# Kernel optimization log

Measured on AMD Instinct MI355X. Metric: run time of the kernel, lower is better.

## Reference

```python
import jax
import jax.numpy as jnp
from jax import lax
import numpy as np

D_MODEL = 1024
BATCH = 16
SEQ = 256
DEPTH = 1
DEC_BATCH = 4
DEC_SEQ = 2048

GRID_W = 64
CHUNK = 64
RET_HEADS = 4
RET_DK = 128
RET_DV = 256
DN_HEADS = 4
DN_DK = 128
DN_DV = 256
CONV_WIDTH = 3
ROPE_BASE = 10000.0
EPS = 1e-6
D_FF = (((8 * D_MODEL + 2) // 3) + 255) // 256 * 256
RET_QK = RET_HEADS * RET_DK
RET_VW = RET_HEADS * RET_DV
DN_QK = DN_HEADS * DN_DK
DN_VW = DN_HEADS * DN_DV
DN_CONV_CH = 2 * DN_QK + DN_VW
IN_WIDTHS = (RET_QK, RET_QK, RET_VW, RET_VW, DN_QK, DN_QK, DN_VW, DN_VW, 2 * DN_HEADS, 2 * DN_HEADS, D_MODEL, D_MODEL)
IN_COLS = 2 * RET_QK + 2 * RET_VW + 2 * DN_QK + 2 * DN_VW + 4 * DN_HEADS + 2 * D_MODEL


def _split_cols(t, widths):
    idx, acc = [], 0
    for w in widths[:-1]:
        acc += w
        idx.append(acc)
    return jnp.split(t, idx, axis=-1)


def _rmsnorm(x, w):
    xf = x.astype(jnp.float32)
    y = xf * lax.rsqrt(jnp.mean(xf * xf, axis=-1, keepdims=True) + EPS)
    return (y * w.astype(jnp.float32)).astype(x.dtype)


def _l2norm(x):
    xf = x.astype(jnp.float32)
    return xf * lax.rsqrt(jnp.sum(xf * xf, axis=-1, keepdims=True) + EPS)


def _flip(t):
    return t[:, ::-1]


def _to_chunks(t):
    B, L = t.shape[:2]
    t = t.reshape((B, L // CHUNK, CHUNK) + t.shape[2:])
    perm = (1, 0, 3, 2) + tuple(range(4, t.ndim))
    return jnp.transpose(t, perm)


def _from_chunks(t):
    n, B, H, C, d = t.shape
    return jnp.transpose(t, (1, 0, 3, 2, 4)).reshape(B, n * C, H, d)


def _grid_rope(L):
    rows = L // GRID_W
    row_idx = jnp.repeat(jnp.arange(rows, dtype=jnp.float32), GRID_W)
    col_idx = (jnp.arange(L) % GRID_W).astype(jnp.float32)
    n_freq = RET_DK // 4
    freqs = ROPE_BASE ** (-jnp.arange(n_freq, dtype=jnp.float32) / n_freq)
    ang = jnp.concatenate([row_idx[:, None] * freqs, col_idx[:, None] * freqs], axis=-1)
    return jnp.cos(ang), jnp.sin(ang)


def _apply_rope(x, cos, sin):
    xp = x.astype(jnp.float32).reshape(x.shape[:-1] + (x.shape[-1] // 2, 2))
    x0, x1 = xp[..., 0], xp[..., 1]
    c, s = cos[None, :, None, :], sin[None, :, None, :]
    out = jnp.stack([x0 * c - x1 * s, x0 * s + x1 * c], axis=-1)
    return out.reshape(x.shape).astype(x.dtype)


def _short_conv(x, w):
    C = x.shape[-1]
    pad = CONV_WIDTH // 2
    return lax.conv_general_dilated(x, w[:, None, :].astype(x.dtype), window_strides=(1,), padding=[(pad, pad)], dimension_numbers=('NWC', 'WIO', 'NWC'), feature_group_count=C)


def _retention_chunked(q, k, v, log_gamma, s0):
    qc, kc, vc = (_to_chunks(t.astype(jnp.float32)) for t in (q, k, v))
    pos = jnp.arange(CHUNK, dtype=jnp.float32)
    diff = pos[:, None] - pos[None, :]
    lower = diff >= 0
    lg = log_gamma.astype(jnp.float32)[:, None, None]
    intra = jnp.where(lower, jnp.exp(lg * jnp.where(lower, diff, 0.0)), 0.0)
    q_dec = jnp.exp(lg[:, :, 0] * (pos + 1.0))
    k_dec = jnp.exp(lg[:, :, 0] * (CHUNK - 1.0 - pos))
    c_dec = jnp.exp(lg[:, 0, 0] * CHUNK)

    def step(S, inp):
        qi, ki, vi = inp
        scores = jnp.einsum('bhid,bhjd->bhij', qi, ki) * intra
        o = jnp.einsum('bhij,bhjv->bhiv', scores, vi) + jnp.einsum('bhid,bhdv->bhiv', qi, S) * q_dec[..., None]
        S = S * c_dec[:, None, None] + jnp.einsum('bhjd,bhjv->bhdv', ki * k_dec[..., None], vi)
        return S, o

    S, oc = lax.scan(step, s0.astype(jnp.float32), (qc, kc, vc))
    return _from_chunks(oc), S


def _gated_delta_chunked(q, k, v, beta, log_alpha, s0):
    qc, kc, vc = (_to_chunks(t.astype(jnp.float32)) for t in (q, k, v))
    bc, ac = _to_chunks(beta.astype(jnp.float32)), _to_chunks(log_alpha.astype(jnp.float32))
    tril = jnp.tril(jnp.ones((CHUNK, CHUNK), dtype=bool))
    strict = jnp.tril(jnp.ones((CHUNK, CHUNK), dtype=bool), -1)
    eye = jnp.eye(CHUNK, dtype=jnp.float32)

    def step(S, inp):
        qi, ki, vi, bi, ai = inp
        g = jnp.cumsum(ai, axis=-1)
        decay = jnp.exp(jnp.where(tril, g[..., :, None] - g[..., None, :], -jnp.inf))
        kb = ki * bi[..., None]
        a_mat = eye + jnp.where(strict, jnp.einsum('bhid,bhjd->bhij', kb, ki) * decay, 0.0)
        u = lax.linalg.triangular_solve(a_mat, vi * bi[..., None], left_side=True, lower=True, unit_diagonal=True)
        w = lax.linalg.triangular_solve(a_mat, kb * jnp.exp(g)[..., None], left_side=True, lower=True, unit_diagonal=True)
        v_new = u - jnp.einsum('bhcd,bhdv->bhcv', w, S)
        scores = jnp.einsum('bhid,bhjd->bhij', qi, ki) * decay
        o = jnp.einsum('bhcd,bhdv->bhcv', qi * jnp.exp(g)[..., None], S) + jnp.einsum('bhij,bhjv->bhiv', scores, v_new)
        g_last = g[..., -1:]
        S = S * jnp.exp(g_last)[..., None] + jnp.einsum('bhcd,bhcv->bhdv', ki * jnp.exp(g_last - g)[..., None], v_new)
        return S, o

    S, oc = lax.scan(step, s0.astype(jnp.float32), (qc, kc, vc, bc, ac))
    return _from_chunks(oc), S


def _token_mixers(h, p, s_ret0, s_dn0, rope):
    B, L, _ = h.shape
    proj = h @ p['w_in']
    r_q, r_k, r_v, r_g, d_q, d_k, d_v, d_z, d_b, d_a, g_r, g_d = _split_cols(proj, IN_WIDTHS)

    rq = r_q.reshape(B, L, RET_HEADS, RET_DK) * (RET_DK ** -0.5)
    rk = r_k.reshape(B, L, RET_HEADS, RET_DK)
    rv = r_v.reshape(B, L, RET_HEADS, RET_DV)
    if rope is not None:
        rq = _apply_rope(rq, rope[0], rope[1])
        rk = _apply_rope(rk, rope[0], rope[1])
    log_gamma = jax.nn.log_sigmoid(p['ret_decay_logit'].astype(jnp.float32))
    o_f, sr_f = _retention_chunked(rq, rk, rv, log_gamma[0], s_ret0[:, 0])
    o_b, sr_b = _retention_chunked(_flip(rq), _flip(rk), _flip(rv), log_gamma[1], s_ret0[:, 1])
    o_r = o_f + _flip(o_b)
    mu = jnp.mean(o_r, axis=-1, keepdims=True)
    var = jnp.mean(jnp.square(o_r - mu), axis=-1, keepdims=True)
    o_r = (o_r - mu) * lax.rsqrt(var + EPS) * p['ret_gn_w'].astype(jnp.float32).reshape(RET_HEADS, RET_DV)
    y_r = (jax.nn.silu(r_g) * o_r.reshape(B, L, RET_VW).astype(h.dtype)) @ p['w_ret_o']

    qkv = jax.nn.silu(_short_conv(jnp.concatenate([d_q, d_k, d_v], axis=-1), p['conv_w']))
    dq, dk, dv = _split_cols(qkv, (DN_QK, DN_QK, DN_VW))
    dq = _l2norm(dq.reshape(B, L, DN_HEADS, DN_DK)) * (DN_DK ** -0.5)
    dk = _l2norm(dk.reshape(B, L, DN_HEADS, DN_DK))
    dv = dv.reshape(B, L, DN_HEADS, DN_DV)
    beta = jax.nn.sigmoid(d_b.astype(jnp.float32)).reshape(B, L, 2, DN_HEADS)
    log_alpha = -jnp.exp(p['dn_a_log'].astype(jnp.float32)) * jax.nn.softplus(d_a.astype(jnp.float32).reshape(B, L, 2, DN_HEADS) + p['dn_dt_bias'].astype(jnp.float32))
    od_f, sd_f = _gated_delta_chunked(dq, dk, dv, beta[:, :, 0], log_alpha[:, :, 0], s_dn0[:, 0])
    od_b, sd_b = _gated_delta_chunked(_flip(dq), _flip(dk), _flip(dv), _flip(beta[:, :, 1]), _flip(log_alpha[:, :, 1]), s_dn0[:, 1])
    o_d = od_f + _flip(od_b)
    o_d = o_d * lax.rsqrt(jnp.mean(o_d * o_d, axis=-1, keepdims=True) + EPS) * p['dn_norm_w'].astype(jnp.float32)
    o_d = o_d * jax.nn.silu(d_z.astype(jnp.float32).reshape(B, L, DN_HEADS, DN_DV))
    y_d = o_d.reshape(B, L, DN_VW).astype(h.dtype) @ p['w_dn_o']

    merged = jax.nn.sigmoid(g_r) * y_r + jax.nn.sigmoid(g_d) * y_d
    out = merged @ p['w_out']
    return out, jnp.stack([sr_f, sr_b], axis=1), jnp.stack([sd_f, sd_b], axis=1)


def _layer(x, cond, s_ret0, s_dn0, rope, p):
    mod = (jax.nn.silu(cond) @ p['w_mod'] + p['b_mod'])[:, None, :]
    sh1, sc1, g1, sh2, sc2, g2 = jnp.split(mod, 6, axis=-1)
    nw = p['norm_w']
    h = _rmsnorm(x, nw[0]) * (1 + sc1) + sh1
    m, s_ret, s_dn = _token_mixers(h, p, s_ret0, s_dn0, rope)
    x = x + g1 * _rmsnorm(m, nw[1])
    h = _rmsnorm(x, nw[2]) * (1 + sc2) + sh2
    gate, up = jnp.split(h @ p['w_ffn_in'], 2, axis=-1)
    f = (jax.nn.silu(gate) * up) @ p['w_ffn_out']
    x = x + g2 * _rmsnorm(f, nw[3])
    return x, s_ret, s_dn


def setup_inputs(seed: int = 0) -> dict:
    key = jax.random.key(seed)
    ks = jax.random.split(key, 24)
    f32 = jnp.float32

    def nrm(k, shape, scale):
        return jax.random.normal(k, shape, f32) * scale

    heads_exp = 5.0 + jnp.arange(RET_HEADS, dtype=f32)
    ret_logit0 = jnp.log(jnp.exp2(heads_exp) - 1.0)
    dt = jnp.exp(jax.random.uniform(ks[12], (DEPTH, 2, DN_HEADS), f32, np.log(1e-3), np.log(1e-1)))
    return {
        'x_prompt': nrm(ks[0], (BATCH, SEQ, D_MODEL), 1.0),
        'x_sample': nrm(ks[1], (DEC_BATCH, DEC_SEQ, D_MODEL), 1.0),
        'c': nrm(ks[2], (DEC_BATCH, D_MODEL), 1.0),
        'state_ret': nrm(ks[3], (DEC_BATCH, DEPTH, 2, RET_HEADS, RET_DK, RET_DV), 0.1),
        'state_dn': nrm(ks[4], (DEC_BATCH, DEPTH, 2, DN_HEADS, DN_DK, DN_DV), 0.1),
        'c_ctx': nrm(ks[5], (D_MODEL,), 1.0),
        'w_mod': nrm(ks[6], (DEPTH, D_MODEL, 6 * D_MODEL), 0.5 * D_MODEL ** -0.5),
        'b_mod': nrm(ks[7], (DEPTH, 6 * D_MODEL), 0.02),
        'norm_w': 1.0 + nrm(ks[8], (DEPTH, 4, D_MODEL), 0.02),
        'w_in': nrm(ks[9], (DEPTH, D_MODEL, IN_COLS), D_MODEL ** -0.5),
        'conv_w': nrm(ks[10], (DEPTH, CONV_WIDTH, DN_CONV_CH), CONV_WIDTH ** -0.5),
        'ret_decay_logit': ret_logit0 + nrm(ks[11], (DEPTH, 2, RET_HEADS), 0.1),
        'ret_gn_w': 1.0 + nrm(ks[13], (DEPTH, RET_VW), 0.02),
        'dn_a_log': jnp.log(jax.random.uniform(ks[14], (DEPTH, 2, DN_HEADS), f32, 1.0, 16.0)),
        'dn_dt_bias': dt + jnp.log(-jnp.expm1(-dt)),
        'dn_norm_w': 1.0 + nrm(ks[15], (DEPTH, DN_DV), 0.02),
        'w_ret_o': nrm(ks[16], (DEPTH, RET_VW, D_MODEL), RET_VW ** -0.5),
        'w_dn_o': nrm(ks[17], (DEPTH, DN_VW, D_MODEL), DN_VW ** -0.5),
        'w_out': nrm(ks[18], (DEPTH, D_MODEL, D_MODEL), D_MODEL ** -0.5),
        'w_ffn_in': nrm(ks[19], (DEPTH, D_MODEL, 2 * D_FF), D_MODEL ** -0.5),
        'w_ffn_out': nrm(ks[20], (DEPTH, D_FF, D_MODEL), D_FF ** -0.5),
    }


def reference(x_prompt, x_sample, c, state_ret, state_dn, c_ctx, w_mod, b_mod, norm_w, w_in, conv_w, ret_decay_logit, ret_gn_w, dn_a_log, dn_dt_bias, dn_norm_w, w_ret_o, w_dn_o, w_out, w_ffn_in, w_ffn_out):
    rope = _grid_rope(x_sample.shape[1])
    ctx_cond = c_ctx[None, :]
    n_ctx = x_prompt.shape[0]
    zero_ret = jnp.zeros((n_ctx, 2, RET_HEADS, RET_DK, RET_DV), jnp.float32)
# ... rest of the reference not shown
```

## Files before the change

kernel.hip:

```cpp
#include <hip/hip_runtime.h>
#include <hip/hip_cooperative_groups.h>
#include <cstdio>
#include <cstdint>
namespace cg = cooperative_groups;

#define LAS __attribute__((address_space(3)))
typedef unsigned short bf16_t;
typedef short bf16x8 __attribute__((ext_vector_type(8)));
typedef float f32x4 __attribute__((ext_vector_type(4)));
typedef float f32x2 __attribute__((ext_vector_type(2)));
typedef unsigned u32x4 __attribute__((ext_vector_type(4)));
typedef unsigned u32x2 __attribute__((ext_vector_type(2)));

constexpr int D = 1024, MCTX = 4096, MLAT = 8192, MTOT = 12288, LCTX = 256, LLAT = 2048, NCTX = 16, NLAT = 4;
constexpr int NH = 4, DK = 128, DV = 256, DFF = 2816, INC = 8208;
constexpr float EPS = 1e-6f;
constexpr float QSCALE = 0.08838834764831845f;
constexpr int NTHREADS = 512, NWAVES = 8;
constexpr int LDS_BYTES = 135168;
constexpr int Q_RQ = 0, Q_RK = 512, Q_RV = 1024, Q_DQ = 2048, Q_DK = 2560, Q_DV = 3072, LDQ = 4096;
constexpr int G_RG = 0, G_DZ = 1024, G_GR = 2048, G_GD = 3072, LDG = 4096;
constexpr int C_RQ = 0, C_RG = 2048, C_DQ = 3072, C_DZ = 5120, C_DB = 6144, C_GR = 6160;

constexpr size_t MiB = 1u << 20;
// ... 301 lines not shown
        PG8_LDA(At, 1, 1); PG8_STAGE(PG8_SA(1, 0), a3, voffA);
        PG8_BAR; PG8_WAIT_L(0); PG8_MMA(1, 0, At, B0); PG8_BAR; PG8_SCHED;
        PG8_STAGE(PG8_SB(1, 1), b3 + hstep, voffB);
        PG8_WAIT_V(6); PG8_BAR; PG8_MMA(1, 1, At, B1); PG8_BAR;
      }
    }
    if constexpr (ALIGN_EPI) { if (wr == 0) PG8_BAR; }
    if constexpr (!Epi::AFTER_DRAIN) { E(acc, cur, wr, wc, fr, fq); S.done(cur); }
    if (!has_next) break;
#pragma unroll
    for (int a = 0; a < 2; ++a)
#pragma unroll
      for (int b = 0; b < 2; ++b)
#pragma unroll
        for (int m = 0; m < 4; ++m)
#pragma unroll
          for (int n = 0; n < 2; ++n) acc[a][b][m][n] = (f32x4){0.f, 0.f, 0.f, 0.f};
    cur = nxt; cA = nA; cB = nB; ++ui;
    if constexpr (ALIGN_EPI) { if (wr == 1) PG8_BAR; }
  }
  PG8_WAIT_V(0);
  if constexpr (!ALIGN_EPI) { if (wr == 0) PG8_BAR; }
  PG8_BAR;
#undef PG8_SA
#undef PG8_SB
#undef PG8_STAGE
#undef PG8_LDA
#undef PG8_LDB
#undef PG8_MMA
#undef PG8_WAIT_V
#undef PG8_WAIT_L
#undef PG8_BAR
#undef PG8_SCHED
}
}

typedef float f32x16 __attribute__((ext_vector_type(16)));
typedef float f32x8 __attribute__((ext_vector_type(8)));
typedef short s16x4 __attribute__((ext_vector_type(4)));
typedef __bf16 bfx8 __attribute__((ext_vector_type(8)));
#define MFMA32(a, b, c) __builtin_amdgcn_mfma_f32_32x32x16_bf16((a), (b), (c), 0, 0, 0)
__device__ __forceinline__ bf16x8 cvt8(f32x8 t) { return __builtin_bit_cast(bf16x8, __builtin_convertvector(t, bfx8)); }
__device__ __forceinline__ bf16x8 pack8(const f32x16& x, int s) {
  const f32x8 t = {x[8 * s], x[8 * s + 1], x[8 * s + 2], x[8 * s + 3], x[8 * s + 4], x[8 * s + 5], x[8 * s + 6], x[8 * s + 7]};
  return cvt8(t);
}
__device__ __forceinline__ f32x16 zero16() { f32x16 z; for (int i = 0; i < 16; ++i) z[i] = 0.f; return z; }
__device__ __forceinline__ unsigned off_b(unsigned row, unsigned ch) { return 256u * row + 16u * (ch ^ (((row & 3u) << 2) | ((row >> 2) & 3u))); }
__device__ __forceinline__ int swap12(int p) { return ((p & 1) << 1) | (p >> 1); }
__device__ __forceinline__ bf16x8 lds_rd128(LAS unsigned char* lds, unsigned off) { return *(const LAS bf16x8*)(lds + off); }
__device__ __forceinline__ bf16x8 lds_tr2(LAS unsigned char* lds, unsigned off_lo, unsigned off_hi) {
  const s16x4 lo = __builtin_amdgcn_ds_read_tr16_b64_v4i16((LAS s16x4*)(lds + off_lo));
  const s16x4 hi = __builtin_amdgcn_ds_read_tr16_b64_v4i16((LAS s16x4*)(lds + off_hi));
  return __builtin_shufflevector(lo, hi, 0, 1, 2, 3, 4, 5, 6, 7);
}
__device__ __forceinline__ void glds16(const void* g, LAS unsigned char* l) {
  unsigned keep; const unsigned dst = __builtin_amdgcn_readfirstlane((unsigned)(size_t)l);
  asm volatile("s_mov_b32 %0, m0\n\ts_mov_b32 m0, %2\n\ts_nop 0\n\tglobal_load_lds_dwordx4 %1, off\n\ts_mov_b32 m0, %0" : "=&s"(keep) : "v"(g), "s"(dst) : "memory");
}
__device__ __forceinline__ unsigned rowfrag_off(int lane, int mt, int ks) { return off_b(32 * mt + (lane & 31), 2 * ks + (lane >> 5)); }
__device__ __forceinline__ unsigned vtr_off(int lane, int cb, int ks, int sec) {
  const int g = lane >> 4, i = lane & 15, hh = g >> 1, half16 = g & 1, qq = i >> 2, p = i & 3;
  const int row = 16 * ks + 4 * hh + 8 * sec + qq, col = cb + 16 * half16 + 4 * p;
  return off_b(row, col >> 3) + (col & 7) * 2;
}
__device__ __forceinline__ unsigned ktr_off(int lane, int mt, int ks, int sec) {
  const int g = lane >> 4, i = lane & 15, hh = g >> 1, half16 = g & 1, qq = i >> 2, p = i & 3;
  const int row = 16 * ks + 4 * hh + 8 * sec + qq, col = 32 * mt + 16 * half16 + 4 * swap12(p);
  return off_b(row, col >> 3) + (col & 7) * 2;
}
__device__ __forceinline__ int crow(int reg, int h) { return (reg & 3) + 8 * (reg >> 2) + 4 * h; }
__device__ __forceinline__ int srow(int reg, int h) { return 16 * (reg >> 3) + 8 * h + 4 * ((reg >> 2) & 1) + (reg & 3); }
__device__ __forceinline__ void rowscale(f32x16& a, const LAS float* vec, int h, float sgn) {
#pragma unroll
  for (int g4 = 0; g4 < 4; ++g4) { const f32x4 s = *(const LAS f32x4*)(vec + 8 * g4 + 4 * h);
    a[4 * g4] *= s.x * sgn; a[4 * g4 + 1] *= s.y * sgn; a[4 * g4 + 2] *= s.z * sgn; a[4 * g4 + 3] *= s.w * sgn; }
}
__device__ __forceinline__ void stage_img_piece(const unsigned char* src, size_t pitch, LAS unsigned char* img, int pc, int lane) {
  const unsigned row = 4 * pc + (lane >> 4), chp = lane & 15, ch = chp ^ (((row & 3u) << 2) | ((row >> 2) & 3u));
  glds16(src + (size_t)row * pitch + ch * 16, img + 1024 * pc);
}
constexpr int SC_BUF = 66560, SC_Q = 0, SC_K = 16384, SC_M = 32768, SC_V = 50176, SC_VEC = 2 * SC_BUF;
constexpr int DN_BLOB = 17408, RT_BLOB = 8192;
__device__ __forceinline__ void scan_stage(LAS unsigned char* lds, int buf, int type, int dir, int h, int gc, const bf16_t* QKV, const bf16_t* KBUF,
                                           const unsigned char* MATS_RT, const unsigned char* MATS_DN, int half, int w, int lane) {
  const size_t row0 = (size_t)gc * 64;
  const unsigned char* rowp = (const unsigned char*)(QKV + row0 * LDQ);
  const unsigned char* qsrc = rowp + (type ? Q_DQ + h * DK : Q_RQ + h * DK) * 2;
  const unsigned char* ksrc = rowp + (type ? Q_DK + h * DK : Q_RK + h * DK) * 2; size_t kpitch = LDQ * 2;
  if (!type && dir) { ksrc = (const unsigned char*)(KBUF + row0 * 512 + h * DK); kpitch = 1024; }
  const unsigned char* vsrc = rowp + (type ? Q_DV + h * DV : Q_RV + h * DV) * 2 + half * 256;
  LAS unsigned char* B = lds + buf * SC_BUF;
#pragma unroll
  for (int i = 0; i < 2; ++i) { const int pc = w + 8 * i;
    stage_img_piece(qsrc, LDQ * 2, B + SC_Q, pc, lane); stage_img_piece(ksrc, kpitch, B + SC_K, pc, lane);
    stage_img_piece(vsrc, LDQ * 2, B + SC_V, pc, lane); }
  const unsigned char* blob = type ? MATS_DN + (size_t)((gc * 4 + h) * 2 + dir) * DN_BLOB : MATS_RT + (size_t)((gc * 4 + h) * 2 + dir) * RT_BLOB;
  const int np = type ? 17 : 8;
  for (int pc = w; pc < np; pc += 8) glds16(blob + pc * 1024 + lane * 16, B + SC_M + pc * 1024);
}

__device__ __forceinline__ void transpose_item(const float* W, int ldw, int K, int src_col0, bf16_t* WT, int dst_row0, int k0, LAS float* scr, int lane) {
#pragma unroll 8
  for (int i = 0; i < 32; ++i) { const int kk = 2 * i + (lane >> 5); scr[kk * 33 + (lane & 31)] = W[(size_t)(k0 + kk) * ldw + src_col0 + (lane & 31)]; }
  asm volatile("s_waitcnt lgkmcnt(0)" ::: "memory");
  const int c = lane & 7;
#pragma unroll
  for (int j = 0; j < 4; ++j) { const int n = (lane >> 3) + 8 * j; const LAS float* s = scr + (8 * c) * 33 + n;
    u32x4 o; o.x = pk2(s[0 * 33], s[1 * 33]); o.y = pk2(s[2 * 33], s[3 * 33]); o.z = pk2(s[4 * 33], s[5 * 33]); o.w = pk2(s[6 * 33], s[7 * 33]);
    *(u32x4*)(WT + (size_t)(dst_row0 + n) * K + k0 + 8 * c) = o; }
  asm volatile("s_waitcnt lgkmcnt(0)" ::: "memory");
}

template <class ColMap> __device__ __forceinline__ void transpose_matrix(const float* W, int ldw, int K, int N, bf16_t* WT, ColMap cm, LAS float* scr, int gw, int ngw, int lane) {
  const int nblk = N / 32, items = (K / 64) * nblk;
  for (int it = gw; it < items; it += ngw) { const int kb = it / nblk, nb = it % nblk; transpose_item(W, ldw, K, cm(32 * nb), WT, 32 * nb, 64 * kb, scr, lane); }
}

__global__ void __launch_bounds__(NTHREADS) fwd_megakernel(Params p) {
  extern __shared__ __attribute__((aligned(16))) unsigned char lds_raw[];
  LAS unsigned char* lds = (LAS unsigned char*)lds_raw;
  cg::grid_group grid = cg::this_grid();
  volatile LAS unsigned* bar_st = (volatile LAS unsigned*)(lds + LDS_BYTES - 64);
  if (threadIdx.x < 2) bar_st[threadIdx.x] = 0u;
  __syncthreads();
  const XcdBarrier xbar = xcd_barrier_post((unsigned*)(p.ws + WS_BAR), bar_st);
  if (p.ws == nullptr) grid.sync();
#define GRID_BARRIER() xcd_barrier(xbar, wave)
  const int wave = __builtin_amdgcn_readfirstlane(threadIdx.x >> 6);
#define PHASE_TID() int lane_p = lane_id(); asm volatile("" : "+v"(lane_p)); const int lane = lane_p, tid = (wave << 6) | lane; (void)tid;
  const int G = gridDim.x, bid = blockIdx.x;
  const int gw = bid * NWAVES + wave, ngw = G * NWAVES;
  unsigned char* ws = p.ws;
  float* MOD = (float*)(ws + WS_MOD);
  f32x2* ROPE = (f32x2*)(ws + WS_ROPE);
  float* BA = (float*)(ws + WS_BA);
  float* DECLG = (float*)(ws + WS_MOD + 122880);
  bf16_t* WQKV = (bf16_t*)(ws + WS_WQKV); bf16_t* WGATE = (bf16_t*)(ws + WS_WGATE);
  bf16_t* WRO = (bf16_t*)(ws + WS_WRO); bf16_t* WDO = (bf16_t*)(ws + WS_WDO); bf16_t* WOUT = (bf16_t*)(ws + WS_WOUT);
  bf16_t* HB = (bf16_t*)(ws + WS_H);
  bf16_t* QKV = (bf16_t*)(ws + WS_QKV);
  bf16_t* KBUF = (bf16_t*)(ws + WS_KB); bf16_t* HALO = (bf16_t*)(ws + WS_HALO);
  unsigned char* MATS_RT = ws + WS_MATS_RT; unsigned char* MATS_DN = ws + WS_MATS_DN;
  unsigned char* LSCR = ws + WS_O; constexpr int LSCR_STRIDE = 16896;
  bf16_t* ODF = (bf16_t*)(ws + WS_O); bf16_t* ODB = ODF + (size_t)MTOT * D;
  bf16_t* ORF = (bf16_t*)p.out; bf16_t* ORB = ORF + (size_t)MTOT * D;
  float* NS_RET = p.out + (size_t)MTOT * D; float* NS_DN = NS_RET + (size_t)NCTX * 2 * NH * DK * DV;

  {
    PHASE_TID();
    LAS float* scr = (LAS float*)(lds + wave * 16384);
    transpose_matrix(p.in[I_WIN], INC, D, 4096, WQKV, [](int n) { return n < 2048 ? n : n + 1024; }, scr, gw, ngw, lane);
    transpose_matrix(p.in[I_WIN], INC, D, 4096, WGATE, [](int n) { return n < 1024 ? C_RG + n : (n < 2048 ? C_DZ + (n - 1024) : C_GR + (n - 2048)); }, scr, gw, ngw, lane);
    transpose_matrix(p.in[I_WRO], D, D, D, WRO, [](int n) { return n; }, scr, gw, ngw, lane);
    transpose_matrix(p.in[I_WDO], D, D, D, WDO, [](int n) { return n; }, scr, gw, ngw, lane);
    transpose_matrix(p.in[I_WOUT], D, D, D, WOUT, [](int n) { return n; }, scr, gw, ngw, lane);
    {
      __syncthreads();
      LAS float* scond = (LAS float*)lds;
      LAS float* red = scond + 5 * D;
      for (int i = tid; i < 5 * D; i += NTHREADS) { const int c = i >> 10, k = i & 1023; scond[i] = siluf(c == 0 ? p.in[I_CCTX][k] : p.in[I_C][(c - 1) * D + k]); }
      __syncthreads();
      for (int it = bid; it < 6 * D / 32; it += G) {
        const int col = it * 32 + (lane & 31), rpar = lane >> 5;
        float acc[5] = {0.f, 0.f, 0.f, 0.f, 0.f};
        const float* wm = p.in[I_WMOD] + (size_t)(128 * wave + rpar) * 6 * D + col;
#pragma unroll 16
        for (int i = 0; i < 64; ++i) { const float wv = wm[(size_t)(2 * i) * 6 * D]; const int k = 128 * wave + 2 * i + rpar;
#pragma unroll
          for (int c = 0; c < 5; ++c) acc[c] += scond[c * D + k] * wv; }
#pragma unroll
        for (int c = 0; c < 5; ++c) { acc[c] += __shfl_xor(acc[c], 32); if (lane < 32) red[(wave * 5 + c) * 32 + lane] = acc[c]; }
        __syncthreads();
        if (tid < 160) { const int c = tid >> 5, n = tid & 31; float s = 0.f;
#pragma unroll
          for (int ww = 0; ww < 8; ++ww) s += red[(ww * 5 + c) * 32 + n];
          MOD[c * 6 * D + it * 32 + n] = s + p.in[I_BMOD][it * 32 + n]; }
        __syncthreads();
      }
    }
    for (int i = bid * NTHREADS + tid; i < LLAT * 64; i += G * NTHREADS) { const int l = i >> 6, pr = i & 63;
      const float freq = powf(10000.f, -(float)(pr & 31) / 32.f); const float ang = (pr < 32 ? (float)(l >> 6) : (float)(l & 63)) * freq;
// ... 195 lines not shown
        *(bf16x8*)(blob_rt + (fi * 64 + lp) * 16) = cvt8(pf); *(bf16x8*)(blob_rt + RT_BLOB + (fi * 64 + lp) * 16) = cvt8(pb);
        *(bf16x8*)(blob_dn + 8192 + (fi * 64 + lp) * 16) = cvt8(df); *(bf16x8*)(blob_dn + DN_BLOB + 8192 + (fi * 64 + lp) * 16) = cvt8(db);
        const LAS float* m3 = (const LAS float*)(lds + PM_KKD);
        float* lf = (float*)(LSCR + (size_t)((gc * 4 + h) * 2) * LSCR_STRIDE); float* lb = (float*)(LSCR + (size_t)((gc * 4 + h) * 2 + 1) * LSCR_STRIDE);
#pragma unroll
        for (int n = 0; n < 8; ++n) { const int e = tid + 512 * n, i = e >> 6, j = e & 63; const float kk = m3[i * 68 + j];
          lf[e] = j < i ? vecs[i] * kk * __expf(vecs[128 + i] - vecs[128 + j]) : 0.f;
          lb[e] = j > i ? vecs[64 + i] * kk * __expf(vecs[192 + i] - vecs[192 + j]) : 0.f; }
        if (tid < 64) { lf[4096 + tid] = vecs[tid]; lb[4096 + tid] = vecs[64 + tid]; }
        if (tid < 64) { const float gf = vecs[128 + tid], gb = vecs[192 + tid], glf = vecs[256], glb = vecs[257];
          float* vf = (float*)(blob_dn + 16384); float* vb = (float*)(blob_dn + DN_BLOB + 16384);
          vf[tid] = __expf(gf); vf[64 + tid] = __expf(glf - gf); vb[tid] = __expf(gb); vb[64 + tid] = __expf(glb - gb);
          if (tid == 0) { vf[128] = __expf(glf); vb[128] = __expf(glb); } }
      }
    }
  }
  GRID_BARRIER();

  {
    PHASE_TID();
    LAS unsigned short* tl = (LAS unsigned short*)(lds + wave * 16384);
    for (int it = gw; it < 1536; it += ngw) {
      int lane_o = lane_id(); asm volatile("" : "+v"(lane_o));
      const int ln = lane_o; const bool flip = it & 1; const int cl = flip ? 63 - ln : ln;
      const float* Lm = (const float*)(LSCR + (size_t)it * LSCR_STRIDE);
      float T[64], Lr[64];
#pragma unroll
      for (int i = 0; i < 64; ++i) Lr[i] = Lm[(flip ? 63 - i : i) * 64 + cl];
      const float bc = Lm[4096 + cl];
      __builtin_amdgcn_sched_barrier(0);
#pragma unroll
      for (int i = 0; i < 64; ++i) {
        const float lrow = Lr[i];
        float t0 = (ln == i) ? 1.f : 0.f, t1 = 0.f;
#pragma unroll
        for (int j = 0; j < i; ++j) { const float lj = __int_as_float(__builtin_amdgcn_readlane(__float_as_int(lrow), j)); if (j & 1) t1 -= lj * T[j]; else t0 -= lj * T[j]; }
        T[i] = t0 + t1;
        __builtin_amdgcn_sched_barrier(0);
      }
#pragma unroll
      for (int i = 0; i < 64; ++i) tl[(flip ? 63 - i : i) * 72 + cl] = (unsigned short)f2bf(T[i] * bc);
      asm volatile("s_waitcnt lgkmcnt(0)" ::: "memory");
      unsigned char* blob = MATS_DN + (size_t)it * DN_BLOB;
      const int frow = ln & 31, fhq = ln >> 5;
#pragma unroll
      for (int f = 0; f < 8; ++f) { const int mt = f >> 2, ks = f & 3;
        const LAS unsigned short* rp = tl + (32 * mt + frow) * 72 + 16 * ks + 4 * fhq;
        const u32x2 lo = *(const LAS u32x2*)rp, hi = *(const LAS u32x2*)(rp + 8);
        *(u32x4*)(blob + (f * 64 + ln) * 16) = (u32x4){lo.x, lo.y, hi.x, hi.y}; }
      asm volatile("s_waitcnt lgkmcnt(0)" ::: "memory");
    }
  }
  GRID_BARRIER();

  {
    PHASE_TID();
    const int w = wave, cb = (w & 3) * 32; const bool act = w < 4;
    LAS float* qdec = (LAS float*)(lds + SC_VEC);
    const int stride = bid < 128 ? 1000000 : (G - 128);
    for (int item = bid; item < 640; item += stride) {
      const int ci = item >> 1, half = item & 1;
      int lane_c = lane_id(); asm volatile("" : "+v"(lane_c));
      const int lane = lane_c, tid = (wave << 6) | lane, r32 = lane & 31, hl = lane >> 5;
      int type, sq, h, dir, chunk0, nsteps; bool lat;
      if (ci < 64) { lat = true; type = ci >> 5; sq = (ci >> 3) & 3; h = (ci >> 1) & 3; dir = ci & 1; chunk0 = 64 + 32 * sq; nsteps = 32; }
      else { const int c = ci - 64; lat = false; type = c >> 7; sq = (c >> 3) & 15; h = (c >> 1) & 3; dir = c & 1; chunk0 = 4 * sq; nsteps = 4; }
      f32x16 S[4];
      {
        const float* s0 = (type ? p.in[I_SDN] : p.in[I_SRET]) + ((((size_t)sq * 2 + dir) * NH + h) * DK) * DV + 128 * half + cb + r32;
        if (lat) {
#pragma unroll
          for (int mt = 0; mt < 4; ++mt)
#pragma unroll
            for (int reg = 0; reg < 16; ++reg) S[mt][reg] = s0[(size_t)(32 * mt + srow(reg, hl)) * DV];
        } else {
#pragma unroll
          for (int mt = 0; mt < 4; ++mt) S[mt] = zero16();
        }
      }
      const float lg = DECLG[dir * 4 + h];
      const float c64 = __expf(64.f * lg);
      __syncthreads();
      if (tid < 64) qdec[tid] = __expf(lg * (dir ? (float)(64 - tid) : (float)(tid + 1)));
      scan_stage(lds, 0, type, dir, h, chunk0 + (dir ? nsteps - 1 : 0), QKV, KBUF, MATS_RT, MATS_DN, half, w, lane);
      bf16_t* O = type ? (dir ? ODB : ODF) : (dir ? ORB : ORF);
      for (int s = 0; s < nsteps; ++s) {
        int ln = lane; asm volatile("" : "+v"(ln));
        const int r32s = ln & 31, hls = ln >> 5;
        const int buf = s & 1, gc = chunk0 + (dir ? nsteps - 1 - s : s);
        asm volatile("s_waitcnt vmcnt(0)" ::: "memory");
        __syncthreads();
        if (s + 1 < nsteps) scan_stage(lds, buf ^ 1, type, dir, h, chunk0 + (dir ? nsteps - 2 - s : s + 1), QKV, KBUF, MATS_RT, MATS_DN, half, w, ln);
        if (!act) continue;
        LAS unsigned char* B = lds + buf * SC_BUF;
        bf16x8 Bv[4];
#pragma unroll
        for (int ks = 0; ks < 4; ++ks) Bv[ks] = lds_tr2(B + SC_V, vtr_off(ln, cb, ks, 0), vtr_off(ln, cb, ks, 1));
        bf16_t* ob = O + (size_t)gc * 64 * D + h * DV + 128 * half + cb + r32s;
        if (type) {
          const LAS float* eg = (const LAS float*)(B + SC_M + 16384); const LAS float* cgv = eg + 64; const float egl = eg[128];
          bf16x8 Br[4];
          {
            f32x16 ra[2]; ra[0] = zero16(); ra[1] = zero16();
#pragma unroll
            for (int ks = 0; ks < 8; ++ks) { const bf16x8 sb = pack8(S[ks >> 1], ks & 1);
              ra[0] = MFMA32(lds_rd128(B + SC_K, rowfrag_off(ln, 0, ks)), sb, ra[0]); ra[1] = MFMA32(lds_rd128(B + SC_K, rowfrag_off(ln, 1, ks)), sb, ra[1]); }
#pragma unroll
            for (int mt = 0; mt < 2; ++mt) { rowscale(ra[mt], eg + 32 * mt, hls, -1.f); Br[2 * mt] = pack8(ra[mt], 0); Br[2 * mt + 1] = pack8(ra[mt], 1); }
          }
          __builtin_amdgcn_sched_barrier(0);
          f32x16 vn[2]; vn[0] = zero16(); vn[1] = zero16();
#pragma unroll
          for (int ks = 0; ks < 4; ++ks)
#pragma unroll
            for (int mt = 0; mt < 2; ++mt) { const bf16x8 tf = lds_rd128(B + SC_M, (mt * 4 + ks) * 1024 + ln * 16);
              vn[mt] = MFMA32(tf, Bv[ks], vn[mt]); vn[mt] = MFMA32(tf, Br[ks], vn[mt]); }
          bf16x8 Bn[4];
#pragma unroll
          for (int mt = 0; mt < 2; ++mt) { Bn[2 * mt] = pack8(vn[mt], 0); Bn[2 * mt + 1] = pack8(vn[mt], 1); }
          __builtin_amdgcn_sched_barrier(0);
          {
            f32x16 oa[2]; oa[0] = zero16(); oa[1] = zero16();
#pragma unroll
            for (int ks = 0; ks < 8; ++ks) { const bf16x8 sb = pack8(S[ks >> 1], ks & 1);
              oa[0] = MFMA32(lds_rd128(B + SC_Q, rowfrag_off(ln, 0, ks)), sb, oa[0]); oa[1] = MFMA32(lds_rd128(B + SC_Q, rowfrag_off(ln, 1, ks)), sb, oa[1]); }
#pragma unroll
            for (int mt = 0; mt < 2; ++mt) rowscale(oa[mt], eg + 32 * mt, hls, 1.f);
#pragma unroll
            for (int ks = 0; ks < 4; ++ks)
#pragma unroll
              for (int mt = 0; mt < 2; ++mt) oa[mt] = MFMA32(lds_rd128(B + SC_M, 8192 + (mt * 4 + ks) * 1024 + ln * 16), Bn[ks], oa[mt]);
#pragma unroll
            for (int mt = 0; mt < 2; ++mt)
#pragma unroll
              for (int s2 = 0; s2 < 2; ++s2) { const bf16x8 pk = pack8(oa[mt], s2);
#pragma unroll
                for (int j = 0; j < 8; ++j) ob[(size_t)(32 * mt + crow(8 * s2 + j, hls)) * D] = (bf16_t)pk[j]; }
          }
          __builtin_amdgcn_sched_barrier(0);
#pragma unroll
          for (int mt = 0; mt < 2; ++mt) { rowscale(vn[mt], cgv + 32 * mt, hls, 1.f); Bn[2 * mt] = pack8(vn[mt], 0); Bn[2 * mt + 1] = pack8(vn[mt], 1); }
#pragma unroll
          for (int mt = 0; mt < 4; ++mt) S[mt] = S[mt] * egl;
#pragma unroll
          for (int ks = 0; ks < 4; ++ks)
#pragma unroll
            for (int mt = 0; mt < 4; ++mt) S[mt] = MFMA32(lds_tr2(B + SC_K, ktr_off(ln, mt, ks, 0), ktr_off(ln, mt, ks, 1)), Bn[ks], S[mt]);
          __builtin_amdgcn_sched_barrier(0);
        } else {
          {
            f32x16 oa[2]; oa[0] = zero16(); oa[1] = zero16();
#pragma unroll
            for (int ks = 0; ks < 8; ++ks) { const bf16x8 sb = pack8(S[ks >> 1], ks & 1);
              oa[0] = MFMA32(lds_rd128(B + SC_Q, rowfrag_off(ln, 0, ks)), sb, oa[0]); oa[1] = MFMA32(lds_rd128(B + SC_Q, rowfrag_off(ln, 1, ks)), sb, oa[1]); }
#pragma unroll
            for (int mt = 0; mt < 2; ++mt) rowscale(oa[mt], qdec + 32 * mt, hls, 1.f);
#pragma unroll
            for (int ks = 0; ks < 4; ++ks)
#pragma unroll
              for (int mt = 0; mt < 2; ++mt) oa[mt] = MFMA32(lds_rd128(B + SC_M, (mt * 4 + ks) * 1024 + ln * 16), Bv[ks], oa[mt]);
#pragma unroll
            for (int mt = 0; mt < 2; ++mt)
#pragma unroll
              for (int s2 = 0; s2 < 2; ++s2) { const bf16x8 pk = pack8(oa[mt], s2);
#pragma unroll
                for (int j = 0; j < 8; ++j) ob[(size_t)(32 * mt + crow(8 * s2 + j, hls)) * D] = (bf16_t)pk[j]; }
          }
          __builtin_amdgcn_sched_barrier(0);
#pragma unroll
          for (int mt = 0; mt < 4; ++mt) S[mt] = S[mt] * c64;
#pragma unroll
          for (int ks = 0; ks < 4; ++ks)
#pragma unroll
            for (int mt = 0; mt < 4; ++mt) S[mt] = MFMA32(lds_tr2(B + SC_K, ktr_off(ln, mt, ks, 0), ktr_off(ln, mt, ks, 1)), Bv[ks], S[mt]);
          __builtin_amdgcn_sched_barrier(0);
        }
      }
      if (!lat && act) {
        int ln3 = lane_id(); asm volatile("" : "+v"(ln3)); const int hl3 = ln3 >> 5;
        float* so = (type ? NS_DN : NS_RET) + ((((size_t)sq * 2 + dir) * NH + h) * DK) * DV + 128 * half + cb + (ln3 & 31);
#pragma unroll
        for (int mt = 0; mt < 4; ++mt)
#pragma unroll
          for (int reg = 0; reg < 16; ++reg) so[(size_t)(32 * mt + srow(reg, hl3)) * DV] = S[mt][reg];
      }
    }
  }
  GRID_BARRIER();

  bf16_t* GATES = QKV;
  {
    pg8::Gemm g{HB, WGATE, MTOT, 4096, D}; pg8::StaticOrder S; S.init(MTOT, 4096, G, bid);
    pg8::EpiBf16Act<1> E{GATES, LDG};
    pg8::gemm_phase<pg8::EpiBf16Act<1>, pg8::StaticOrder, true, true>(lds, g, S, E, wave);
  }
  GRID_BARRIER();

  bf16_t* AR = (bf16_t*)(ws + WS_AR); bf16_t* AD = (bf16_t*)(ws + WS_AD);
  {
    PHASE_TID();
    for (int m = gw; m < MTOT; m += ngw) {
      u32x2 rf[4], rb[4], df[4], db[4], gr[4], gd[4]; f32x4 gw4[4];
#pragma unroll
      for (int h = 0; h < 4; ++h) { const size_t base = (size_t)m * D + h * DV + 4 * lane;
        rf[h] = *(const u32x2*)(ORF + base); rb[h] = *(const u32x2*)(ORB + base); df[h] = *(const u32x2*)(ODF + base); db[h] = *(const u32x2*)(ODB + base);
        gr[h] = *(const u32x2*)(GATES + (size_t)m * LDG + G_RG + h * DV + 4 * lane); gd[h] = *(const u32x2*)(GATES + (size_t)m * LDG + G_DZ + h * DV + 4 * lane);
        gw4[h] = *(const f32x4*)(p.in[I_GNW] + h * DV + 4 * lane); }
      const f32x4 dw4 = *(const f32x4*)(p.in[I_DNW] + 4 * lane);
      float v[4][4], u[4][4], mu[4], rs[4], rd[4];
#pragma unroll
      for (int h = 0; h < 4; ++h) { v[h][0] = lo_bf(rf[h].x) + lo_bf(rb[h].x); v[h][1] = hi_bf(rf[h].x) + hi_bf(rb[h].x); v[h][2] = lo_bf(rf[h].y) + lo_bf(rb[h].y); v[h][3] = hi_bf(rf[h].y) + hi_bf(rb[h].y);
        u[h][0] = lo_bf(df[h].x) + lo_bf(db[h].x); u[h][1] = hi_bf(df[h].x) + hi_bf(db[h].x); u[h][2] = lo_bf(df[h].y) + lo_bf(db[h].y); u[h][3] = hi_bf(df[h].y) + hi_bf(db[h].y);
        mu[h] = (v[h][0] + v[h][1]) + (v[h][2] + v[h][3]); rd[h] = (u[h][0] * u[h][0] + u[h][1] * u[h][1]) + (u[h][2] * u[h][2] + u[h][3] * u[h][3]); }
#pragma unroll
      for (int o = 1; o < 64; o <<= 1) {
#pragma unroll
        for (int h = 0; h < 4; ++h) { mu[h] += __shfl_xor(mu[h], o); rd[h] += __shfl_xor(rd[h], o); } }
#pragma unroll
      for (int h = 0; h < 4; ++h) { mu[h] *= (1.f / DV); float q = 0.f;
#pragma unroll
        for (int e = 0; e < 4; ++e) { v[h][e] -= mu[h]; q += v[h][e] * v[h][e]; }
        rs[h] = q; }
#pragma unroll
      for (int o = 1; o < 64; o <<= 1) {
#pragma unroll
        for (int h = 0; h < 4; ++h) rs[h] += __shfl_xor(rs[h], o); }
#pragma unroll
      for (int h = 0; h < 4; ++h) { const size_t base = (size_t)m * D + h * DV + 4 * lane;
        const float r1 = rsqrtf(rs[h] * (1.f / DV) + EPS), r2 = rsqrtf(rd[h] * (1.f / DV) + EPS);
        u32x2 o; o.x = pk2(lo_bf(gr[h].x) * (v[h][0] * r1 * gw4[h].x), hi_bf(gr[h].x) * (v[h][1] * r1 * gw4[h].y)); o.y = pk2(lo_bf(gr[h].y) * (v[h][2] * r1 * gw4[h].z), hi_bf(gr[h].y) * (v[h][3] * r1 * gw4[h].w));
        *(u32x2*)(AR + base) = o;
        o.x = pk2(u[h][0] * r2 * dw4.x * lo_bf(gd[h].x), u[h][1] * r2 * dw4.y * hi_bf(gd[h].x)); o.y = pk2(u[h][2] * r2 * dw4.z * lo_bf(gd[h].y), u[h][3] * r2 * dw4.w * hi_bf(gd[h].y));
        *(u32x2*)(AD + base) = o; }
    }
  }
  GRID_BARRIER();

  bf16_t* T1 = HB;
  {
    pg8::Gemm g{AR, WRO, MTOT, D, D}; pg8::StaticOrder S; S.init(MTOT, D, G, bid);
    pg8::EpiGateMul E{T1, D, GATES + G_GR, LDG, nullptr};
    pg8::gemm_phase<pg8::EpiGateMul, pg8::StaticOrder, true, true>(lds, g, S, E, wave);
  }
  GRID_BARRIER();
  bf16_t* MERGED = (bf16_t*)(ws + WS_MERGED);
  {
    pg8::Gemm g{AD, WDO, MTOT, D, D}; pg8::StaticOrder S; S.init(MTOT, D, G, bid);
    pg8::EpiGateMul E{MERGED, D, GATES + G_GD, LDG, T1};
    pg8::gemm_phase<pg8::EpiGateMul, pg8::StaticOrder, true, true>(lds, g, S, E, wave);
  }
  GRID_BARRIER();
  float* M1 = (float*)(ws + WS_O);
  {
    pg8::Gemm g{MERGED, WOUT, MTOT, D, D}; pg8::StaticOrder S; S.init(MTOT, D, G, bid);
    pg8::EpiF32 E{M1, D};
    pg8::gemm_phase<pg8::EpiF32, pg8::StaticOrder, true, true>(lds, g, S, E, wave);
  }
  GRID_BARRIER();

// ... 98 lines not shown
```

Before: 935.6 us.

## Transpose scan output MFMAs for row-wise stores and prefetch LDS fragments

In the chunked retention/delta-net scan, the output accumulation now swaps the MFMA operand order so each lane holds contiguous output columns. This lets it write packed 4-element stores instead of scattered 2-byte stores. LDS fragment reads are software-pipelined one step ahead of the MFMAs in the row and state-update loops, and per-stage global-to-LDS copies use precomputed lane offsets with scalar bases. The aim is less store traffic, less address math and hidden LDS latency, at the cost of more registers and inline-asm m0 handling.

```diff
diff --git a/kernel.hip b/kernel.hip
--- a/kernel.hip
+++ b/kernel.hip
@@ -407,22 +407,36 @@
 }
 constexpr int SC_BUF = 66560, SC_Q = 0, SC_K = 16384, SC_M = 32768, SC_V = 50176, SC_VEC = 2 * SC_BUF;
 constexpr int DN_BLOB = 17408, RT_BLOB = 8192;
+__device__ __forceinline__ void glds16_s(const unsigned char* base_uniform, unsigned voff, LAS unsigned char* l) {
+  unsigned keep; const unsigned dst = __builtin_amdgcn_readfirstlane((unsigned)(size_t)l);
+  const unsigned long long b = (unsigned long long)(size_t)base_uniform;
+  const unsigned long long bs = ((unsigned long long)(unsigned)__builtin_amdgcn_readfirstlane((unsigned)(b >> 32)) << 32) | (unsigned)__builtin_amdgcn_readfirstlane((unsigned)b);
+  asm volatile("s_mov_b32 %0, m0\n\ts_mov_b32 m0, %3\n\ts_nop 0\n\tglobal_load_lds_dwordx4 %1, %2\n\ts_mov_b32 m0, %0" : "=&s"(keep) : "v"(voff), "s"(bs), "s"(dst) : "memory");
+}
+struct StageOff { unsigned q[2], k[2], m; };
+__device__ __forceinline__ StageOff scan_stage_offsets(int w, int lane, unsigned kpitch) {
+  StageOff o;
+#pragma unroll
+  for (int i = 0; i < 2; ++i) { const unsigned pc = w + 8 * i, row = 4 * pc + (lane >> 4), chp = lane & 15, ch = chp ^ (((row & 3u) << 2) | ((row >> 2) & 3u));
+    o.q[i] = row * (unsigned)(LDQ * 2) + ch * 16; o.k[i] = row * kpitch + ch * 16; }
+  o.m = lane * 16;
+  return o;
+}
 __device__ __forceinline__ void scan_stage(LAS unsigned char* lds, int buf, int type, int dir, int h, int gc, const bf16_t* QKV, const bf16_t* KBUF,
-                                           const unsigned char* MATS_RT, const unsigned char* MATS_DN, int half, int w, int lane) {
+                                           const unsigned char* MATS_RT, const unsigned char* MATS_DN, int half, int w, const StageOff& so) {
   const size_t row0 = (size_t)gc * 64;
   const unsigned char* rowp = (const unsigned char*)(QKV + row0 * LDQ);
   const unsigned char* qsrc = rowp + (type ? Q_DQ + h * DK : Q_RQ + h * DK) * 2;
-  const unsigned char* ksrc = rowp + (type ? Q_DK + h * DK : Q_RK + h * DK) * 2; size_t kpitch = LDQ * 2;
-  if (!type && dir) { ksrc = (const unsigned char*)(KBUF + row0 * 512 + h * DK); kpitch = 1024; }
+  const unsigned char* ksrc = rowp + (type ? Q_DK + h * DK : Q_RK + h * DK) * 2;
+  if (!type && dir) ksrc = (const unsigned char*)(KBUF + row0 * 512 + h * DK);
   const unsigned char* vsrc = rowp + (type ? Q_DV + h * DV : Q_RV + h * DV) * 2 + half * 256;
   LAS unsigned char* B = lds + buf * SC_BUF;
 #pragma unroll
   for (int i = 0; i < 2; ++i) { const int pc = w + 8 * i;
-    stage_img_piece(qsrc, LDQ * 2, B + SC_Q, pc, lane); stage_img_piece(ksrc, kpitch, B + SC_K, pc, lane);
-    stage_img_piece(vsrc, LDQ * 2, B + SC_V, pc, lane); }
+    glds16_s(qsrc, so.q[i], B + SC_Q + 1024 * pc); glds16_s(ksrc, so.k[i], B + SC_K + 1024 * pc); glds16_s(vsrc, so.q[i], B + SC_V + 1024 * pc); }
   const unsigned char* blob = type ? MATS_DN + (size_t)((gc * 4 + h) * 2 + dir) * DN_BLOB : MATS_RT + (size_t)((gc * 4 + h) * 2 + dir) * RT_BLOB;
   const int np = type ? 17 : 8;
-  for (int pc = w; pc < np; pc += 8) glds16(blob + pc * 1024 + lane * 16, B + SC_M + pc * 1024);
+  for (int pc = w; pc < np; pc += 8) glds16_s(blob + pc * 1024, so.m, B + SC_M + pc * 1024);
 }
 
 __device__ __forceinline__ void transpose_item(const float* W, int ldw, int K, int src_col0, bf16_t* WT, int dst_row0, int k0, LAS float* scr, int lane) {
@@ -784,7 +798,8 @@
       const float c64 = __expf(64.f * lg);
       __syncthreads();
       if (tid < 64) qdec[tid] = __expf(lg * (dir ? (float)(64 - tid) : (float)(tid + 1)));
-      scan_stage(lds, 0, type, dir, h, chunk0 + (dir ? nsteps - 1 : 0), QKV, KBUF, MATS_RT, MATS_DN, half, w, lane);
+      const StageOff soff = scan_stage_offsets(w, lane, (!type && dir) ? 1024u : (unsigned)(LDQ * 2));
+      scan_stage(lds, 0, type, dir, h, chunk0 + (dir ? nsteps - 1 : 0), QKV, KBUF, MATS_RT, MATS_DN, half, w, soff);
       bf16_t* O = type ? (dir ? ODB : ODF) : (dir ? ORB : ORF);
       for (int s = 0; s < nsteps; ++s) {
         int ln = lane; asm volatile("" : "+v"(ln));
@@ -792,91 +807,104 @@
         const int buf = s & 1, gc = chunk0 + (dir ? nsteps - 1 - s : s);
         asm volatile("s_waitcnt vmcnt(0)" ::: "memory");
         __syncthreads();
-        if (s + 1 < nsteps) scan_stage(lds, buf ^ 1, type, dir, h, chunk0 + (dir ? nsteps - 2 - s : s + 1), QKV, KBUF, MATS_RT, MATS_DN, half, w, ln);
+        if (s + 1 < nsteps) scan_stage(lds, buf ^ 1, type, dir, h, chunk0 + (dir ? nsteps - 2 - s : s + 1), QKV, KBUF, MATS_RT, MATS_DN, half, w, soff);
         if (!act) continue;
         LAS unsigned char* B = lds + buf * SC_BUF;
+        bf16_t* ob = O + (size_t)gc * 64 * D + h * DV + 128 * half + cb + r32s;
+#define SB_ do { __builtin_amdgcn_sched_barrier(0); asm volatile("" : "+v"(ln)); } while (0)
+#define STORE_O(acc) do { _Pragma("unroll") for (int mt_ = 0; mt_ < 2; ++mt_) _Pragma("unroll") for (int s2_ = 0; s2_ < 2; ++s2_) { const bf16x8 pk_ = pack8(acc[mt_], s2_); \
+                          _Pragma("unroll") for (int j_ = 0; j_ < 8; ++j_) ob[(size_t)(32 * mt_ + crow(8 * s2_ + j_, ln >> 5)) * D] = (bf16_t)pk_[j_]; } } while (0)
+#define LOAD_BV() do { _Pragma("unroll") for (int ks_ = 0; ks_ < 4; ++ks_) Bv[ks_] = lds_tr2(B + SC_V, vtr_off(ln, cb, ks_, 0), vtr_off(ln, cb, ks_, 1)); } while (0)
+#define ROWS_AB(acc, IMG) do { bf16x8 f0_[2], f1_[2]; \
+            f0_[0] = lds_rd128(B + (IMG), rowfrag_off(ln, 0, 0)); f0_[1] = lds_rd128(B + (IMG), rowfrag_off(ln, 1, 0)); \
+            _Pragma("unroll") for (int ks_ = 0; ks_ < 8; ++ks_) { \
+              if (ks_ + 1 < 8) { f1_[0] = lds_rd128(B + (IMG), rowfrag_off(ln, 0, ks_ + 1)); f1_[1] = lds_rd128(B + (IMG), rowfrag_off(ln, 1, ks_ + 1)); } \
+              const bf16x8 sb_ = pack8(S[ks_ >> 1], ks_ & 1); \
+              acc[0] = MFMA32(f0_[0], sb_, acc[0]); acc[1] = MFMA32(f0_[1], sb_, acc[1]); \
+              f0_[0] = f1_[0]; f0_[1] = f1_[1]; } } while (0)
+#define ROWS_T(acc, IMG) do { bf16x8 f0_[2], f1_[2];   \
+            f0_[0] = lds_rd128(B + (IMG), rowfrag_off(ln, 0, 0)); f0_[1] = lds_rd128(B + (IMG), rowfrag_off(ln, 1, 0)); \
+            _Pragma("unroll") for (int ks_ = 0; ks_ < 8; ++ks_) { \
+              if (ks_ + 1 < 8) { f1_[0] = lds_rd128(B + (IMG), rowfrag_off(ln, 0, ks_ + 1)); f1_[1] = lds_rd128(B + (IMG), rowfrag_off(ln, 1, ks_ + 1)); } \
+              const bf16x8 sb_ = pack8(S[ks_ >> 1], ks_ & 1); \
+              acc[0] = MFMA32(sb_, f0_[0], acc[0]); acc[1] = MFMA32(sb_, f0_[1], acc[1]); \
+              f0_[0] = f1_[0]; f0_[1] = f1_[1]; } } while (0)
+#define STORE_OT(acc) do { _Pragma("unroll") for (int nt_ = 0; nt_ < 2; ++nt_) { bf16_t* orow_ = obt + (size_t)(32 * nt_) * D; \
+            _Pragma("unroll") for (int g_ = 0; g_ < 4; ++g_) { u32x2 w_; w_.x = pk2(acc[nt_][4 * g_], acc[nt_][4 * g_ + 1]); w_.y = pk2(acc[nt_][4 * g_ + 2], acc[nt_][4 * g_ + 3]); \
+              *(u32x2*)(orow_ + 8 * g_) = w_; } } } while (0)
+#define S_UPDATE(X, SCL) do { bf16x8 g0_[4], g1_[4]; \
+            _Pragma("unroll") for (int mt_ = 0; mt_ < 4; ++mt_) g0_[mt_] = lds_tr2(B + SC_K, ktr_off(ln, mt_, 0, 0), ktr_off(ln, mt_, 0, 1)); \
+            _Pragma("unroll") for (int mt_ = 0; mt_ < 4; ++mt_) S[mt_] = S[mt_] * (SCL); \
+            _Pragma("unroll") for (int ks_ = 0; ks_ < 4; ++ks_) { \
+              if (ks_ + 1 < 4) { _Pragma("unroll") for (int mt_ = 0; mt_ < 4; ++mt_) g1_[mt_] = lds_tr2(B + SC_K, ktr_off(ln, mt_, ks_ + 1, 0), ktr_off(ln, mt_, ks_ + 1, 1)); } \
+              _Pragma("unroll") for (int mt_ = 0; mt_ < 4; ++mt_) S[mt_] = MFMA32(g0_[mt_], X[ks_], S[mt_]); \
+              _Pragma("unroll") for (int mt_ = 0; mt_ < 4; ++mt_) g0_[mt_] = g1_[mt_]; } } while (0)
         bf16x8 Bv[4];
-#pragma unroll
-        for (int ks = 0; ks < 4; ++ks) Bv[ks] = lds_tr2(B + SC_V, vtr_off(ln, cb, ks, 0), vtr_off(ln, cb, ks, 1));
-        bf16_t* ob = O + (size_t)gc * 64 * D + h * DV + 128 * half + cb + r32s;
         if (type) {
           const LAS float* eg = (const LAS float*)(B + SC_M + 16384); const LAS float* cgv = eg + 64; const float egl = eg[128];
           bf16x8 Br[4];
-          {
-            f32x16 ra[2]; ra[0] = zero16(); ra[1] = zero16();
-#pragma unroll
-            for (int ks = 0; ks < 8; ++ks) { const bf16x8 sb = pack8(S[ks >> 1], ks & 1);
-              ra[0] = MFMA32(lds_rd128(B + SC_K, rowfrag_off(ln, 0, ks)), sb, ra[0]); ra[1] = MFMA32(lds_rd128(B + SC_K, rowfrag_off(ln, 1, ks)), sb, ra[1]); }
-#pragma unroll
-            for (int mt = 0; mt < 2; ++mt) { rowscale(ra[mt], eg + 32 * mt, hls, -1.f); Br[2 * mt] = pack8(ra[mt], 0); Br[2 * mt + 1] = pack8(ra[mt], 1); }
-          }
-          __builtin_amdgcn_sched_barrier(0);
+          { f32x16 ra[2]; ra[0] = zero16(); ra[1] = zero16();
+            ROWS_AB(ra, SC_K);
+#pragma unroll
+            for (int mt = 0; mt < 2; ++mt) { rowscale(ra[mt], eg + 32 * mt, ln >> 5, -1.f); Br[2 * mt] = pack8(ra[mt], 0); Br[2 * mt + 1] = pack8(ra[mt], 1); } }
+          SB_;
+          LOAD_BV();
+          bf16x8 tf[8];
+#pragma unroll
+          for (int i = 0; i < 8; ++i) tf[i] = lds_rd128(B + SC_M, i * 1024 + ln * 16);
           f32x16 vn[2]; vn[0] = zero16(); vn[1] = zero16();
 #pragma unroll
           for (int ks = 0; ks < 4; ++ks)
 #pragma unroll
-            for (int mt = 0; mt < 2; ++mt) { const bf16x8 tf = lds_rd128(B + SC_M, (mt * 4 + ks) * 1024 + ln * 16);
-              vn[mt] = MFMA32(tf, Bv[ks], vn[mt]); vn[mt] = MFMA32(tf, Br[ks], vn[mt]); }
-          bf16x8 Bn[4];
-#pragma unroll
-          for (int mt = 0; mt < 2; ++mt) { Bn[2 * mt] = pack8(vn[mt], 0); Bn[2 * mt + 1] = pack8(vn[mt], 1); }
-          __builtin_amdgcn_sched_barrier(0);
-          {
-            f32x16 oa[2]; oa[0] = zero16(); oa[1] = zero16();
-#pragma unroll
-            for (int ks = 0; ks < 8; ++ks) { const bf16x8 sb = pack8(S[ks >> 1], ks & 1);
-              oa[0] = MFMA32(lds_rd128(B + SC_Q, rowfrag_off(ln, 0, ks)), sb, oa[0]); oa[1] = MFMA32(lds_rd128(B + SC_Q, rowfrag_off(ln, 1, ks)), sb, oa[1]); }
-#pragma unroll
-            for (int mt = 0; mt < 2; ++mt) rowscale(oa[mt], eg + 32 * mt, hls, 1.f);
-#pragma unroll
-            for (int ks = 0; ks < 4; ++ks)
-#pragma unroll
-              for (int mt = 0; mt < 2; ++mt) oa[mt] = MFMA32(lds_rd128(B + SC_M, 8192 + (mt * 4 + ks) * 1024 + ln * 16), Bn[ks], oa[mt]);
-#pragma unroll
-            for (int mt = 0; mt < 2; ++mt)
-#pragma unroll
-              for (int s2 = 0; s2 < 2; ++s2) { const bf16x8 pk = pack8(oa[mt], s2);
-#pragma unroll
-                for (int j = 0; j < 8; ++j) ob[(size_t)(32 * mt + crow(8 * s2 + j, hls)) * D] = (bf16_t)pk[j]; }
-          }
-          __builtin_amdgcn_sched_barrier(0);
-#pragma unroll
-          for (int mt = 0; mt < 2; ++mt) { rowscale(vn[mt], cgv + 32 * mt, hls, 1.f); Bn[2 * mt] = pack8(vn[mt], 0); Bn[2 * mt + 1] = pack8(vn[mt], 1); }
-#pragma unroll
-          for (int mt = 0; mt < 4; ++mt) S[mt] = S[mt] * egl;
+            for (int mt = 0; mt < 2; ++mt) { vn[mt] = MFMA32(tf[mt * 4 + ks], Bv[ks], vn[mt]); vn[mt] = MFMA32(tf[mt * 4 + ks], Br[ks], vn[mt]); }
+          SB_;
+          bf16x8 Bn[4], Bc[4];
+#pragma unroll
+          for (int mt = 0; mt < 2; ++mt) { Bn[2 * mt] = pack8(vn[mt], 0); Bn[2 * mt + 1] = pack8(vn[mt], 1); rowscale(vn[mt], cgv + 32 * mt, ln >> 5, 1.f); Bc[2 * mt] = pack8(vn[mt], 0); Bc[2 * mt + 1] = pack8(vn[mt], 1); }
+          SB_;
+          f32x16 oa[2]; oa[0] = zero16(); oa[1] = zero16();
+          ROWS_T(oa, SC_Q);
+          SB_;
+#pragma unroll
+          for (int i = 0; i < 8; ++i) tf[i] = lds_rd128(B + SC_M, 8192 + i * 1024 + ln * 16);
+#pragma unroll
+          for (int nt = 0; nt < 2; ++nt) oa[nt] = oa[nt] * eg[32 * nt + (ln & 31)];
 #pragma unroll
           for (int ks = 0; ks < 4; ++ks)
 #pragma unroll
-            for (int mt = 0; mt < 4; ++mt) S[mt] = MFMA32(lds_tr2(B + SC_K, ktr_off(ln, mt, ks, 0), ktr_off(ln, mt, ks, 1)), Bn[ks], S[mt]);
-          __builtin_amdgcn_sched_barrier(0);
+            for (int nt = 0; nt < 2; ++nt) oa[nt] = MFMA32(Bn[ks], tf[nt * 4 + ks], oa[nt]);
+          SB_;
+          { bf16_t* obt = O + ((size_t)gc * 64 + (ln & 31)) * D + h * DV + 128 * half + cb + 4 * (ln >> 5); STORE_OT(oa); }
+          SB_;
+          S_UPDATE(Bc, egl);
+          SB_;
         } else {
-          {
-            f32x16 oa[2]; oa[0] = zero16(); oa[1] = zero16();
-#pragma unroll
-            for (int ks = 0; ks < 8; ++ks) { const bf16x8 sb = pack8(S[ks >> 1], ks & 1);
-              oa[0] = MFMA32(lds_rd128(B + SC_Q, rowfrag_off(ln, 0, ks)), sb, oa[0]); oa[1] = MFMA32(lds_rd128(B + SC_Q, rowfrag_off(ln, 1, ks)), sb, oa[1]); }
-#pragma unroll
-            for (int mt = 0; mt < 2; ++mt) rowscale(oa[mt], qdec + 32 * mt, hls, 1.f);
-#pragma unroll
-            for (int ks = 0; ks < 4; ++ks)
-#pragma unroll
-              for (int mt = 0; mt < 2; ++mt) oa[mt] = MFMA32(lds_rd128(B + SC_M, (mt * 4 + ks) * 1024 + ln * 16), Bv[ks], oa[mt]);
-#pragma unroll
-            for (int mt = 0; mt < 2; ++mt)
-#pragma unroll
-              for (int s2 = 0; s2 < 2; ++s2) { const bf16x8 pk = pack8(oa[mt], s2);
-#pragma unroll
-                for (int j = 0; j < 8; ++j) ob[(size_t)(32 * mt + crow(8 * s2 + j, hls)) * D] = (bf16_t)pk[j]; }
-          }
-          __builtin_amdgcn_sched_barrier(0);
-#pragma unroll
-          for (int mt = 0; mt < 4; ++mt) S[mt] = S[mt] * c64;
+          f32x16 oa[2]; oa[0] = zero16(); oa[1] = zero16();
+          ROWS_T(oa, SC_Q);
+          SB_;
+          LOAD_BV();
+          bf16x8 tf[8];
+#pragma unroll
+          for (int i = 0; i < 8; ++i) tf[i] = lds_rd128(B + SC_M, i * 1024 + ln * 16);
+#pragma unroll
+          for (int nt = 0; nt < 2; ++nt) oa[nt] = oa[nt] * qdec[32 * nt + (ln & 31)];
 #pragma unroll
           for (int ks = 0; ks < 4; ++ks)
 #pragma unroll
-            for (int mt = 0; mt < 4; ++mt) S[mt] = MFMA32(lds_tr2(B + SC_K, ktr_off(ln, mt, ks, 0), ktr_off(ln, mt, ks, 1)), Bv[ks], S[mt]);
-          __builtin_amdgcn_sched_barrier(0);
+            for (int nt = 0; nt < 2; ++nt) oa[nt] = MFMA32(Bv[ks], tf[nt * 4 + ks], oa[nt]);
+          SB_;
+          { bf16_t* obt = O + ((size_t)gc * 64 + (ln & 31)) * D + h * DV + 128 * half + cb + 4 * (ln >> 5); STORE_OT(oa); }
+          SB_;
+          S_UPDATE(Bv, c64);
+          SB_;
         }
+#undef SB_
+#undef STORE_O
+#undef LOAD_BV
+#undef ROWS_AB
+#undef ROWS_T
+#undef STORE_OT
+#undef S_UPDATE
       }
       if (!lat && act) {
         int ln3 = lane_id(); asm volatile("" : "+v"(ln3)); const int hl3 = ln3 >> 5;
```

New measurement: 925.4 us. Within noise of the previous version (-1.1%).
